# Performance work log

Measured on AMD Instinct MI355X. Metric: run time of the kernel, lower is better.

The kernel has to match this reference:

```python
import jax
import jax.numpy as jnp
from jax import lax

D_MODEL = 1024
BATCH = 16
SEQ = 256
DEPTH = 2
DEC_BATCH = 2
DEC_SEQ = 2048
PAST_LEN = 256

GRID_W = 64
HEAD_DIM = 64
NA_HEADS = 6
NA_WIN_ROWS = 8
NA_WIN_COLS = 16
ML_HEADS = 4
ML_CHUNK = 64
GQA_HEADS = 6
GQA_KV_HEADS = 2
Q_BLOCK = 128
ROPE_THETA = 10000.0
N_EXPERTS = 16
EC_CAPACITY = 2
EXPERT_HIDDEN = 2816
NORM_EPS = 1e-6
NA_W = NA_HEADS * HEAD_DIM
ML_W = ML_HEADS * HEAD_DIM
GQA_W = GQA_HEADS * HEAD_DIM
GQA_KV_W = GQA_KV_HEADS * HEAD_DIM
MIX_W = NA_W + ML_W + GQA_W
N_GATES = 4 * ML_HEADS
PROJ_SIZES = (NA_W, NA_W, NA_W, ML_W, ML_W, ML_W, ML_W, N_GATES, GQA_W, GQA_KV_W, GQA_KV_W)
PROJ_W = 3 * NA_W + 4 * ML_W + N_GATES + GQA_W + 2 * GQA_KV_W
DEEPNORM_ALPHA = (2 * DEPTH) ** 0.25
DEEPNORM_BETA = (8 * DEPTH) ** -0.25
ATTN_SCALE = HEAD_DIM ** -0.5
F32 = jnp.float32


def layer_norm(x, g, b):
    xf = x.astype(F32)
    mu = jnp.mean(xf, -1, keepdims=True)
    var = jnp.mean(jnp.square(xf - mu), -1, keepdims=True)
    return ((xf - mu) * lax.rsqrt(var + NORM_EPS) * g + b).astype(x.dtype)


def rms_norm(x, g):
    xf = x.astype(F32)
    return (xf * lax.rsqrt(jnp.mean(xf * xf, -1, keepdims=True) + NORM_EPS) * g).astype(x.dtype)


def adaln_modulation(cond, ada_w, ada_b):
    m = jax.nn.silu(cond) @ ada_w + ada_b
    return jnp.split(m, 6, axis=-1)


def modulate(x, shift, scale):
    return x * (1.0 + scale[:, None, :]) + shift[:, None, :]


def heads(a):
    return a.reshape(*a.shape[:-1], a.shape[-1] // HEAD_DIM, HEAD_DIM)


def split_projection(z):
    parts, start = [], 0
    for size in PROJ_SIZES:
        parts.append(z[..., start:start + size])
        start += size
    return parts


def axial_rope(n_tokens):
    t = jnp.arange(n_tokens)
    row = (t // GRID_W).astype(F32)
    col = (t % GRID_W).astype(F32)
    half = HEAD_DIM // 2
    inv = ROPE_THETA ** (-jnp.arange(0, half, 2, dtype=F32) / half)
    ang_r = row[:, None] * inv
    ang_c = col[:, None] * inv
    ang = jnp.concatenate([ang_r, ang_r, ang_c, ang_c], -1)
    return jnp.cos(ang), jnp.sin(ang)


def rotate_half(x):
    x1, x2 = jnp.split(x, 2, -1)
    return jnp.concatenate([-x2, x1], -1)


def apply_axial_rope(x, cos, sin):
    xf = x.astype(F32)
    xr, xc = jnp.split(xf, 2, -1)
    rot = jnp.concatenate([rotate_half(xr), rotate_half(xc)], -1)
    return (xf * cos[:, None, :] + rot * sin[:, None, :]).astype(x.dtype)


def dense_attention(q, k, v):
    B, S, Hq, d = q.shape
    Hk = k.shape[2]
    qg = q.reshape(B, S, Hk, Hq // Hk, d)
    s = jnp.einsum('bqhgd,bkhd->bhgqk', qg, k).astype(F32) * ATTN_SCALE
    p = jax.nn.softmax(s, -1).astype(v.dtype)
    o = jnp.einsum('bhgqk,bkhd->bqhgd', p, v)
    return o.reshape(B, S, Hq * d)


def neighbourhood_attention(q, k, v, rpb, ctx_k, ctx_v):
    B, L, H, d = q.shape
    rows = L // GRID_W
    kr = min(NA_WIN_ROWS, rows)
    kc = NA_WIN_COLS
    r = jnp.arange(rows)
    row_start = jnp.clip(r - kr // 2, 0, rows - kr)
    row_idx = row_start[:, None] + jnp.arange(kr)
    cq = jnp.arange(GRID_W)
    col_start = jnp.clip(cq - kc // 2, 0, GRID_W - kc)
    ck = jnp.arange(GRID_W)
    in_win = (ck[None, :] >= col_start[:, None]) & (ck[None, :] < col_start[:, None] + kc)
    dr = row_idx - r[:, None]
    dc = jnp.clip(ck[None, :] - cq[:, None], -(kc - 1), kc - 1)
    bias = rpb[:, dr[:, None, :, None] + NA_WIN_ROWS - 1, dc[None, :, None, :] + NA_WIN_COLS - 1]
    bias = jnp.transpose(bias, (1, 2, 0, 3, 4)).astype(F32)
    qg = q.reshape(B, rows, GRID_W, H, d)
    kg = k.reshape(B, rows, GRID_W, H, d)[:, row_idx]
    vg = v.reshape(B, rows, GRID_W, H, d)[:, row_idx]
    s_loc = jnp.einsum('brwhd,brjkhd->brwhjk', qg, kg).astype(F32) * ATTN_SCALE + bias[None]
    s_loc = jnp.where(in_win[None, None, :, None, None, :], s_loc, -jnp.inf)
    s_ctx = jnp.einsum('brwhd,bphd->brwhp', qg, ctx_k).astype(F32) * ATTN_SCALE
    n_loc = kr * GRID_W
    s = jnp.concatenate([s_loc.reshape(B, rows, GRID_W, H, n_loc), s_ctx], -1)
    p = jax.nn.softmax(s, -1).astype(v.dtype)
    p_loc = p[..., :n_loc].reshape(B, rows, GRID_W, H, kr, GRID_W)
    p_ctx = p[..., n_loc:]
    o = jnp.einsum('brwhjk,brjkhd->brwhd', p_loc, vg) + jnp.einsum('brwhp,bphd->brwhd', p_ctx, ctx_v)
    return o.reshape(B, L, H * d)


def gqa_latent(q, k, v, ctx_k, ctx_v):
    B, L, Hq, d = q.shape
    Hk = k.shape[2]
    keys = jnp.concatenate([ctx_k, k], 1)
    vals = jnp.concatenate([ctx_v, v], 1)
    qb = q.reshape(B, L // Q_BLOCK, Q_BLOCK, Hk, Hq // Hk, d).transpose(1, 0, 2, 3, 4, 5)

    def block(qi):
        s = jnp.einsum('bqhgd,bkhd->bhgqk', qi, keys).astype(F32) * ATTN_SCALE
        p = jax.nn.softmax(s, -1).astype(vals.dtype)
        return jnp.einsum('bhgqk,bkhd->bqhgd', p, vals)

    o = lax.map(block, qb)
    return o.transpose(1, 0, 2, 3, 4, 5).reshape(B, L, Hq * d)


def mlstm_chunked(q, k, v, log_i, log_f, c0, n0, m0):
    B, H, L, d = q.shape
    T = ML_CHUNK
    nc = L // T

    def to_chunks(a):
        return jnp.moveaxis(a.reshape(B, H, nc, T, *a.shape[3:]), 2, 0)

    xs = tuple(to_chunks(a) for a in (q, k, v, log_i, log_f))
    causal = jnp.tril(jnp.ones((T, T), bool))

    def step(carry, inp):
        c, n, m = carry
        qc, kc, vc, ic, fc = inp
        b = jnp.cumsum(fc, -1)
        dmat = b[..., :, None] - b[..., None, :] + ic[..., None, :]
        dmat = jnp.where(causal, dmat, -jnp.inf)
        m_inter = b + m[..., None]
        m_j = jnp.maximum(m_inter, jnp.max(dmat, -1))
        w = jnp.exp(dmat - m_j[..., None])
        decay = jnp.exp(m_inter - m_j)
        qk = jnp.einsum('bhjd,bhsd->bhjs', qc, kc) * w
        num = decay[..., None] * jnp.einsum('bhjk,bhkv->bhjv', qc, c) + jnp.einsum('bhjs,bhsv->bhjv', qk, vc)
        den = decay * jnp.einsum('bhjk,bhk->bhj', qc, n) + jnp.sum(qk, -1)
        h = num / jnp.maximum(jnp.abs(den), jnp.exp(-m_j))[..., None]
        b_last = b[..., -1]
        g = b_last[..., None] - b + ic
        m_new = jnp.maximum(b_last + m, jnp.max(g, -1))
        ws = jnp.exp(g - m_new[..., None])
        d_last = jnp.exp(b_last + m - m_new)
        c_new = d_last[..., None, None] * c + jnp.einsum('bhs,bhsk,bhsv->bhkv', ws, kc, vc)
        n_new = d_last[..., None] * n + jnp.einsum('bhs,bhsk->bhk', ws, kc)
        return (c_new, n_new, m_new), h

    (c, n, m), h = lax.scan(step, (c0, n0, m0), xs)
    h = jnp.moveaxis(h, 0, 2).reshape(B, H, L, d)
    return h, c, n, m


def mlstm_mix(ml, norm_g, c0, n0, m0):
    q, k, v, o, g = ml
    gi_f, gf_f, gi_b, gf_b = [jnp.swapaxes(a, 1, 2) for a in jnp.split(g.astype(F32), 4, -1)]
    c0, n0, m0 = c0.astype(F32), n0.astype(F32), m0.astype(F32)
    h_f, cf, nf, mf = mlstm_chunked(q, k, v, gi_f, jax.nn.log_sigmoid(gf_f), c0[:, 0], n0[:, 0], m0[:, 0])
    flip = lambda a: jnp.flip(a, 2)
    h_b, cb, nb, mb = mlstm_chunked(flip(q), flip(k), flip(v), flip(gi_b), jax.nn.log_sigmoid(flip(gf_b)),
                                    c0[:, 1], n0[:, 1], m0[:, 1])
    h = h_f + flip(h_b)
    mu = jnp.mean(h, -1, keepdims=True)
    var = jnp.mean(jnp.square(h - mu), -1, keepdims=True)
    h = (h - mu) * lax.rsqrt(var + NORM_EPS)
    B, H, L, d = h.shape
    h = jnp.swapaxes(h, 1, 2).reshape(B, L, H * d) * norm_g
    out = (h * jax.nn.sigmoid(o.astype(F32))).astype(o.dtype)
    return out, (jnp.stack([cf, cb], 1), jnp.stack([nf, nb], 1), jnp.stack([mf, mb], 1))


def mixer_inputs(h, w_in, b_gate, qk_norm_g):
    z = h @ w_in
    na_q, na_k, na_v, ml_q, ml_k, ml_v, ml_o, ml_g, gq_q, gq_k, gq_v = split_projection(z)
    to_bhld = lambda a: jnp.swapaxes(heads(a), 1, 2).astype(F32)
    na = (heads(na_q), heads(na_k), heads(na_v))
    ml = (to_bhld(ml_q), to_bhld(ml_k) * ATTN_SCALE, to_bhld(ml_v), ml_o, ml_g + b_gate)
    gq = (rms_norm(heads(gq_q), qk_norm_g[0]), rms_norm(heads(gq_k), qk_norm_g[1]), heads(gq_v))
    return na, ml, gq


def context_mixers(h, w_in, b_gate, qk_norm_g, ml_norm_g):
    na, ml, gq = mixer_inputs(h, w_in, b_gate, qk_norm_g)
    B = h.shape[0]
    zc = jnp.zeros((B, 2, ML_HEADS, HEAD_DIM, HEAD_DIM), F32)
    zn = jnp.zeros((B, 2, ML_HEADS, HEAD_DIM), F32)
    zm = jnp.zeros((B, 2, ML_HEADS), F32)
    out_a = dense_attention(*na)
    out_b, (sc, sn, sm) = mlstm_mix(ml, ml_norm_g, zc, zn, zm)
    out_c = dense_attention(*gq)
    mixed = jnp.concatenate([out_a, out_b, out_c], -1)
    return mixed, (na[1], na[2], gq[1], gq[2], sc, sn, sm)


def latent_mixers(h, w_in, b_gate, qk_norm_g, ml_norm_g, rpb, ck_a, cv_a, ck_c, cv_c, sc, sn, sm):
    na, ml, gq = mixer_inputs(h, w_in, b_gate, qk_norm_g)
    out_a = neighbourhood_attention(na[0], na[1], na[2], rpb, ck_a, cv_a)
    out_b, _ = mlstm_mix(ml, ml_norm_g, sc, sn, sm)
    cos, sin = axial_rope(h.shape[1])
    out_c = gqa_latent(apply_axial_rope(gq[0], cos, sin), apply_axial_rope(gq[1], cos, sin), gq[2], ck_c, cv_c)
    return jnp.concatenate([out_a, out_b, out_c], -1)


def expert_choice_ffn(x, router_w, w_gate, w_up, w_down):
    n = x.shape[0]
    cap = EC_CAPACITY * n // N_EXPERTS
    aff = jax.nn.softmax((x @ router_w).astype(F32), -1)
    g, idx = lax.top_k(aff.T, cap)
    xe = x[idx]
    hid = jax.nn.silu(jnp.einsum('ecd,edf->ecf', xe, w_gate)) * jnp.einsum('ecd,edf->ecf', xe, w_up)
# ... rest of the reference not shown
```

## Files before the change

### kernel.hip

```cpp
#ifndef EMU
#include <hip/hip_runtime.h>
#define DEV __device__ __forceinline__
#else
#define DEV static inline __attribute__((always_inline))
#endif
#include <stdint.h>
#include <stddef.h>

#ifndef CFG_D
#define CFG_D 1024
#define CFG_BATCH 16
#define CFG_SEQ 256
#define CFG_DEC_BATCH 2
#define CFG_DEC_SEQ 2048
#define CFG_PAST 256
#define CFG_EH 2816
#endif
constexpr int D = CFG_D, BATCH = CFG_BATCH, SEQ = CFG_SEQ, DEC_BATCH = CFG_DEC_BATCH, DEC_SEQ = CFG_DEC_SEQ, PAST = CFG_PAST, EH = CFG_EH;
constexpr int DEPTH = 2, HD = 64, NAH = 6, MLH = 4, GQH = 6, GQKV = 2, NEXP = 16, GRIDW = 64;
constexpr int NP = BATCH * SEQ, NS = DEC_BATCH * DEC_SEQ, NT = NP + NS, NCOND = 1 + DEC_BATCH;
constexpr int PROJ_W = 2832, MIXW = 1024;
constexpr int CAP_P = SEQ / 8, CAP_S = DEC_SEQ / 8, SLOTS = BATCH * CAP_P + DEC_BATCH * CAP_S;
constexpr int ROWS = DEC_SEQ / GRIDW, KR = ROWS < 8 ? ROWS : 8, KC = 16;
constexpr int NCH_P = SEQ / 64, NCH_S = DEC_SEQ / 64;
// ... 14 lines not shown
enum { I_XP = 0, I_XS, I_C, I_CNAK, I_CNAV, I_CGQK, I_CGQV, I_SC, I_SN, I_SM, I_CCTX, I_ADAW, I_ADAB, I_WIN, I_BGATE, I_WOUT, I_RPB, I_QKG, I_MLG,
       I_LNG, I_LNB, I_RW, I_WG, I_WU, I_WD, N_IN };

constexpr size_t O_YP = 0;
constexpr size_t O_YS = O_YP + (size_t)NP * D;
constexpr size_t O_NAK = O_YS + (size_t)NS * D;
constexpr size_t O_NAV = O_NAK + (size_t)BATCH * DEPTH * SEQ * NAH * HD;
constexpr size_t O_GQK = O_NAV + (size_t)BATCH * DEPTH * SEQ * NAH * HD;
constexpr size_t O_GQV = O_GQK + (size_t)BATCH * DEPTH * SEQ * GQKV * HD;
constexpr size_t O_MC = O_GQV + (size_t)BATCH * DEPTH * SEQ * GQKV * HD;
constexpr size_t O_MN = O_MC + (size_t)BATCH * DEPTH * 2 * MLH * HD * HD;
constexpr size_t O_MM = O_MN + (size_t)BATCH * DEPTH * 2 * MLH * HD;
constexpr size_t O_END = O_MM + (size_t)BATCH * DEPTH * 2 * MLH;

constexpr size_t al256(size_t x) { return (x + 255) & ~(size_t)255; }
constexpr size_t WS_BAR = 0;
constexpr size_t WS_BAR_BYTES = 32768;
constexpr size_t WS_MODS = WS_BAR + WS_BAR_BYTES;
constexpr size_t WS_ROPE = al256(WS_MODS + (size_t)DEPTH * NCOND * 6 * D * 4);
constexpr size_t WS_CNAK = al256(WS_ROPE + 64 * 16 * 2 * 4);
constexpr size_t WS_CNAV = al256(WS_CNAK + (size_t)DEC_BATCH * DEPTH * PAST * NAH * HD * 2);
constexpr size_t WS_CGQK = al256(WS_CNAV + (size_t)DEC_BATCH * DEPTH * PAST * NAH * HD * 2);
constexpr size_t WS_CGQV = al256(WS_CGQK + (size_t)DEC_BATCH * DEPTH * PAST * GQKV * HD * 2);
constexpr size_t WS_XBUF = al256(WS_CGQV + (size_t)DEC_BATCH * DEPTH * PAST * GQKV * HD * 2);
constexpr size_t WS_HMOD = al256(WS_XBUF + (size_t)NT * D * 4);
constexpr size_t WS_GATES = al256(WS_HMOD + (size_t)NT * D * 2);
constexpr size_t WS_NAQ = al256(WS_GATES + (size_t)NT * 16 * 4);
constexpr size_t WS_NAK = al256(WS_NAQ + (size_t)NT * 384 * 2);
constexpr size_t WS_NAV = al256(WS_NAK + (size_t)NT * 384 * 2);
constexpr size_t WS_MLQ = al256(WS_NAV + (size_t)NT * 384 * 2);
constexpr size_t WS_MLK = al256(WS_MLQ + (size_t)NT * 256 * 2);
constexpr size_t WS_MLV = al256(WS_MLK + (size_t)NT * 256 * 2);
constexpr size_t WS_MLO = al256(WS_MLV + (size_t)NT * 256 * 2);
constexpr size_t WS_GQQ = al256(WS_MLO + (size_t)NT * 256 * 2);
constexpr size_t WS_GQK = al256(WS_GQQ + (size_t)NT * 384 * 2);
constexpr size_t WS_GQV = al256(WS_GQK + (size_t)NT * 128 * 2);
constexpr size_t WS_MIXED = al256(WS_GQV + (size_t)NT * 128 * 2);
constexpr size_t WS_U = al256(WS_MIXED + (size_t)NT * MIXW * 2);
constexpr size_t WS_X1 = al256(WS_U + (size_t)NT * D * 4);
constexpr size_t WS_H2 = al256(WS_X1 + (size_t)NT * D * 4);
constexpr size_t WS_AFF = al256(WS_H2 + (size_t)NT * D * 2);
constexpr size_t WS_IDX = al256(WS_AFF + (size_t)NT * 16 * 4);
constexpr size_t WS_GSEL = al256(WS_IDX + (size_t)NEXP * SLOTS * 4);
constexpr size_t WS_TOKSLOT = al256(WS_GSEL + (size_t)NEXP * SLOTS * 4);
constexpr size_t WS_HID = al256(WS_TOKSLOT + (size_t)NT * 16 * 4);
constexpr size_t WS_YE = al256(WS_HID + (size_t)NEXP * SLOTS * EH * 2);
constexpr int MLSUM_STRIDE = 4096 + 64 + 64;
constexpr int N_MLSUM = (BATCH * NCH_P + DEC_BATCH * NCH_S) * MLH * 2;
constexpr size_t WS_MLSUM = al256(WS_YE + (size_t)NEXP * SLOTS * D * 2);
constexpr int PART_STRIDE = 256 * 64 + 512;
constexpr int N_PART = DEC_BATCH * GQH * (DEC_SEQ / 256) * 2;
constexpr size_t WS_PART = al256(WS_MLSUM + (size_t)N_MLSUM * MLSUM_STRIDE * 4);
constexpr size_t WS_TOTAL = al256(WS_PART + (size_t)N_PART * PART_STRIDE * 4);

struct Params {
    const float* in[N_IN];
    float* out;
    char* ws;
    int ph0, ph1;
};

DEV float bf2f(bf16_t s) { unsigned u = ((unsigned)s) << 16; return __builtin_bit_cast(float, u); }
DEV bf16_t f2bf(float f) {
#ifdef EMU
    unsigned u = __builtin_bit_cast(unsigned, f); u += 0x7fffu + ((u >> 16) & 1u); return (bf16_t)(u >> 16);
#else
    return __builtin_bit_cast(bf16_t, (__bf16)f);
#endif
}
DEV unsigned pack2(float a, float b) {
#ifdef EMU
    return (unsigned)f2bf(a) | ((unsigned)f2bf(b) << 16);
#else
    typedef __bf16 b2 __attribute__((ext_vector_type(2))); b2 r; r[0] = (__bf16)a; r[1] = (__bf16)b; return __builtin_bit_cast(unsigned, r);
#endif
}
DEV float fexp(float x) {
#ifdef EMU
    return expf(x);
#else
    return __expf(x);
#endif
}
DEV float sigmoidf_(float x) { return 1.f / (1.f + fexp(-x)); }
DEV float siluf_(float x) { return x / (1.f + fexp(-x)); }
DEV float logsigmoidf_(float x) { return fminf(x, 0.f) - log1pf(expf(-fabsf(x))); }
DEV f16v mfma32(s8v a, s8v b, f16v c) {
#ifdef EMU
    return emu_mfma_32x32x16_bf16(a, b, c);
#else
    typedef __bf16 bf8 __attribute__((ext_vector_type(8)));
    return __builtin_amdgcn_mfma_f32_32x32x16_bf16(__builtin_bit_cast(bf8, a), __builtin_bit_cast(bf8, b), c, 0, 0, 0);
#endif
}
DEV s4v lds_tr16(const void* p) {
#ifdef EMU
    return emu_ds_read_tr16_b64(p);
#else
    typedef s4v __attribute__((address_space(3))) * lp;
    return __builtin_amdgcn_ds_read_tr16_b64_v4i16((lp)(p));
#endif
}
#ifdef EMU
DEV float wave_sum(float v) { for (int m = 32; m >= 1; m >>= 1) v += __shfl_xor(v, m); return v; }
#else
template <int CTRL, int RM> DEV float dpp_f(float v) { return __builtin_bit_cast(float, __builtin_amdgcn_update_dpp(0, __builtin_bit_cast(int, v), CTRL, RM, 0xF, false)); }
DEV float wave_sum(float v) {
    v += dpp_f<0xB1, 0xF>(v); v += dpp_f<0x4E, 0xF>(v); v += dpp_f<0x141, 0xF>(v); v += dpp_f<0x140, 0xF>(v);
    v += dpp_f<0x142, 0xA>(v); v += dpp_f<0x143, 0xC>(v);
    return __builtin_bit_cast(float, __builtin_amdgcn_readlane(__builtin_bit_cast(int, v), 63));
}
#endif
DEV float wave_max(float v) { for (int m = 32; m >= 1; m >>= 1) v = fmaxf(v, __shfl_xor(v, m)); return v; }
DEV f16v f16zero() { f16v z; for (int i = 0; i < 16; ++i) z[i] = 0.f; return z; }

#ifdef EMU
#define VGPR_PIN(x) do {} while (0)
#define SGPR_PIN(x) do {} while (0)
#define SCHED_FENCE() do {} while (0)
#define CFENCE() do {} while (0)
#else
#define SCHED_FENCE() __builtin_amdgcn_sched_barrier(0)
#define SGPR_PIN(x) asm volatile("" : "+s"(x))
#define VGPR_PIN(x) asm volatile("" : "+v"(x))
#define CFENCE() asm volatile("" ::: "memory")
#endif
#ifdef EMU
DEV int get_tid() { return (int)threadIdx.x; }
#else
DEV int get_tid() { int t = threadIdx.x; asm volatile("" : "+v"(t)); return t; }
#endif
struct UnitIter { int i, end, step; };
DEV UnitIter unit_iter(int NU) {
    const int G = (int)gridDim.x, b = (int)blockIdx.x;
    UnitIter it;
#ifndef XCD_MODE
#define XCD_MODE 0
#endif
    if ((G & 7) == 0 && (NU & 7) == 0) { const int W = G >> 3, x = XCD_MODE ? b / W : b & 7, j = XCD_MODE ? b % W : b >> 3, C = NU >> 3; it.i = x * C + j; it.end = (x + 1) * C; it.step = W; }
    else { it.i = b; it.end = NU; it.step = G; }
    return it;
}
DEV int tok_cond(int t) { return t < NP ? 0 : 1 + (t - NP) / DEC_SEQ; }

#ifndef EMU
#define XB_TMO      128
#define XB_XCNT(j)  (256  + 64 * (j))
#define XB_XSUB(j)  (1280 + 64 * (j))
#define XB_XGEN(j)  (2304 + 64 * (j))
#define XB_TOP      3328
#define XB_TOPGEN   3392
#define XCD_BAR_WORDS 3456
#define XB_SPIN_CAP (1u << 20)
#define LAS __attribute__((address_space(3)))
__device__ __forceinline__ unsigned xb_ld(unsigned* p)              { return __hip_atomic_load(p, __ATOMIC_RELAXED, __HIP_MEMORY_SCOPE_AGENT); }
__device__ __forceinline__ unsigned xb_add(unsigned* p, unsigned v) { return __hip_atomic_fetch_add(p, v, __ATOMIC_RELAXED, __HIP_MEMORY_SCOPE_AGENT); }
__device__ __forceinline__ unsigned xb_xcc_id() { return (unsigned)__builtin_amdgcn_s_getreg((3 << 11) | 20) & 0xFu; }
#define XB_SPIN(cond, bar) do { unsigned _sp = 0; while (cond) { __builtin_amdgcn_s_sleep(1); \
    if ((++_sp & 255u) == 0u) { if (xb_ld(&(bar)[XB_TMO])) break; if (_sp > XB_SPIN_CAP) { atomicAdd(&(bar)[XB_TMO], 1u); break; } } } } while (0)
struct XcdBarrier { unsigned* bar; unsigned x; volatile LAS unsigned* st; };
__device__ __forceinline__ XcdBarrier xcd_barrier_post(unsigned* bar, volatile LAS unsigned* st) {
    XcdBarrier b; b.bar = bar; b.x = xb_xcc_id(); b.st = st;
    if (threadIdx.x == 0) (void)xb_add(&bar[XB_XCNT(b.x)], 1u);
    return b;
}
__device__ __forceinline__ void xcd_barrier_complete(unsigned* bar, unsigned x, unsigned& nloc, unsigned& nx) {
    const unsigned G = gridDim.x * gridDim.y * gridDim.z;
    unsigned sum, cnt, mine, sp = 0u;
// ... 311 lines not shown
            const float rstd = 1.f / sqrtf(wave_sum(q) * (1.f / D) + EPS);
            float* dst = (MODE == 1) ? (float*)(p.ws + WS_X1) + (size_t)t * D
                       : (l == DEPTH) ? (t < NP ? p.out + O_YP + (size_t)t * D : p.out + O_YS + (size_t)(t - NP) * D) : (float*)(p.ws + WS_XBUF) + (size_t)t * D;
#pragma unroll
            for (int j = 0; j < EPL; ++j) { v[j] = (v[j] - mu) * rstd * g[j] + bb[j]; dst[lane + 64 * j] = v[j]; }
        }
        if (MODE == 1 || l < DEPTH) {
            const float* sh = mods + ((size_t)l * NCOND + cnd) * 6 * D + (MODE == 1 ? 3 * D : 0); const float* sc = sh + D;
            bf16_t* hb = (bf16_t*)(p.ws + (MODE == 1 ? WS_H2 : WS_HMOD)) + (size_t)t * D;
            {
                float s1[EPL], s0[EPL];
#pragma unroll
                for (int j = 0; j < EPL; ++j) { s1[j] = sc[lane + 64 * j]; s0[j] = sh[lane + 64 * j]; }
#pragma unroll
                for (int j = 0; j < EPL; ++j) { v[j] = v[j] * (1.f + s1[j]) + s0[j]; hb[lane + 64 * j] = f2bf(v[j]); }
            }
            CFENCE();
            float a16[16];
#pragma unroll
            for (int e = 0; e < 16; ++e) a16[e] = 0.f;
#pragma unroll
            for (int j = 0; j < EPL; ++j) {
                const float hv = v[j];
                const float* wr = W16 + (lane + 64 * j) * W16ROW;
#pragma unroll
                for (int q = 0; q < 4; ++q) { const f4v w4 = *(const f4v*)(wr + 4 * q); a16[4 * q] += hv * w4[0]; a16[4 * q + 1] += hv * w4[1]; a16[4 * q + 2] += hv * w4[2]; a16[4 * q + 3] += hv * w4[3]; }
                if (j & 1) CFENCE();
            }
            float mine = -1e30f;
#pragma unroll
            for (int e = 0; e < 16; ++e) { const float sm = wave_sum(a16[e]); if (lane == e) mine = sm; }
            if (MODE == 0) {
                if (lane < 16) ((float*)(p.ws + WS_GATES))[(size_t)t * 16 + lane] = mine + p.in[I_BGATE][l * 16 + lane];
            } else {
                float mx = mine;
                for (int m = 8; m >= 1; m >>= 1) mx = fmaxf(mx, __shfl_xor(mx, m));
                const float ex = lane < 16 ? expf(mine - mx) : 0.f;
                float sm = ex;
                for (int m = 8; m >= 1; m >>= 1) sm += __shfl_xor(sm, m);
                if (lane < 16) ((float*)(p.ws + WS_AFF))[(size_t)t * 16 + lane] = ex / sm;
            }
        }
    }
}

template <int NPL>
DEV void topk_wave(const Params& p, int tb, int cap, int sbase, int e, int lane) {
    const float* aff = (const float*)(p.ws + WS_AFF);
    int* idx = (int*)(p.ws + WS_IDX); float* gsel = (float*)(p.ws + WS_GSEL); int* tokslot = (int*)(p.ws + WS_TOKSLOT);
    unsigned bits[NPL];
#pragma unroll
    for (int i = 0; i < NPL; ++i) bits[i] = __builtin_bit_cast(unsigned, aff[(size_t)(tb + lane + 64 * i) * 16 + e]);
    unsigned T = 0u;
    for (int b = 30; b >= 0; --b) {
        const unsigned cand = T | (1u << b);
        int cnt = 0;
#pragma unroll
        for (int i = 0; i < NPL; ++i) cnt += __popcll(__ballot(bits[i] >= cand));
        if (cnt >= cap) T = cand;
    }
    int ngt = 0;
#pragma unroll
    for (int i = 0; i < NPL; ++i) ngt += __popcll(__ballot(bits[i] > T));
    int need_eq = cap - ngt, run = 0;
    const unsigned long long lt = (1ull << lane) - 1ull;
#pragma unroll
    for (int i = 0; i < NPL; ++i) {
        const bool eq = bits[i] == T;
        const unsigned long long meq = __ballot(eq);
        const int eqrank = __popcll(meq & lt);
        const bool sel = bits[i] > T || (eq && eqrank < need_eq);
        const unsigned long long ms = __ballot(sel);
        const int t = tb + lane + 64 * i;
        if (sel) { const int slot = sbase + run + __popcll(ms & lt); idx[e * SLOTS + slot] = t; gsel[e * SLOTS + slot] = __builtin_bit_cast(float, bits[i]); tokslot[(size_t)t * 16 + e] = slot; }
        else tokslot[(size_t)t * 16 + e] = -1;
        run += __popcll(ms);
        const int neq = __popcll(meq); need_eq -= neq < need_eq ? neq : need_eq;
    }
}
DEV void phase_topk(const Params& p, char* smem) {
    (void)smem;
    const int tid = get_tid(), lane = tid & 63;
    constexpr int US = DEC_BATCH * NEXP, UP = BATCH * NEXP;
    const int gw = blockIdx.x * 8 + (tid >> 6), nw = gridDim.x * 8;
    for (int u = gw; u < US + UP; u += nw) {
        if (u < US) { const int b = u / NEXP, e = u % NEXP; topk_wave<DEC_SEQ / 64>(p, NP + b * DEC_SEQ, CAP_S, BATCH * CAP_P + b * CAP_S, e, lane); }
        else { const int uu = u - US; const int b = uu / NEXP, e = uu % NEXP; topk_wave<SEQ / 64>(p, b * SEQ, CAP_P, b * CAP_P, e, lane); }
    }
}

DEV void store_head_f32(float* dst_f32, const f16v& v0, const f16v& v1, int h) {
#pragma unroll
    for (int ft = 0; ft < 2; ++ft) {
        const f16v& v = ft ? v1 : v0;
#pragma unroll
        for (int g = 0; g < 4; ++g) { f4v o; o[0] = v[4 * g]; o[1] = v[4 * g + 1]; o[2] = v[4 * g + 2]; o[3] = v[4 * g + 3]; *(f4v*)(dst_f32 + ft * 32 + 8 * g + 4 * h) = o; }
    }
}
template <int VAR>
DEV void phase_inproj(const Params& p, char* smem, int l) {
    constexpr int NJ = 22, NU = (NT / 256) * NJ;
    const int tid = get_tid(), lane = tid & 63, wave = tid >> 6, wm = wave & 3, wn = wave >> 2, h = lane >> 5, l31 = lane & 31;
    const bf16_t* hmod = (const bf16_t*)(p.ws + WS_HMOD);
    const float* rope = (const float*)(p.ws + WS_ROPE);
    constexpr int NMB = NT / 256, RPX = (NMB % 8 == 0) ? NMB / 8 : NMB;
    const UnitIter it = unit_iter(NU);
    for (int u = it.i; u < it.end; u += it.step) {
        const int mb = (u / (RPX * NJ)) * RPX + u % RPX, j = (u / RPX) % NJ;
        const int colbase = j < 17 ? 128 * j : 2192 + 128 * (j - 17);
        const unsigned ao = ((unsigned)(mb * 256 + (tid >> 3)) * D + (tid & 7) * 8) * 2;
        const unsigned bvo = (unsigned)(colbase + 4 * (tid & 31)) * 4 + (unsigned)(tid >> 5) * (PROJ_W * 4);
        const unsigned blds = (unsigned)(tid >> 5) * 320u + (unsigned)(tid & 31) * 8u;
        gemm_tile<2, VAR>(smem, make_rsrc(hmod), ao, ao + 128u * D, ao + 256u * D, ao + 384u * D, make_rsrc(p.in[I_WIN] + (size_t)l * D * PROJ_W), bvo, blds, PROJ_W * 4, D, [&](f16v (&acc)[2][2]) {
            int lane_e = lane; VGPR_PIN(lane_e); const int lane = lane_e, l31 = lane_e & 31, h = lane_e >> 5; (void)l31; (void)h;
            const int cb = colbase + wn * 64;
            char* stg = wave_stage_ptr(smem, wave);
            const int t0 = mb * 256 + wm * 64;
            const bool isP = t0 < NP;
            bf16_t* dstb; size_t dstride;
            int f32out = 0, fhead = 0, fheads = 0; size_t fbase = 0;
            int mode = 0;
            if (cb < 1152) {
                const int seg = cb / 384, head = (cb % 384) / 64;
                dstb = (bf16_t*)(p.ws + (seg == 0 ? WS_NAQ : seg == 1 ? WS_NAK : WS_NAV)) + (size_t)t0 * 384 + head * 64; dstride = 384;
                if (seg >= 1 && isP) { f32out = 1; fbase = seg == 1 ? O_NAK : O_NAV; fhead = head; fheads = NAH; }
            } else if (cb < 2176) {
                const int seg = (cb - 1152) / 256, head = ((cb - 1152) % 256) / 64;
                dstb = (bf16_t*)(p.ws + (seg == 0 ? WS_MLQ : seg == 1 ? WS_MLK : seg == 2 ? WS_MLV : WS_MLO)) + (size_t)t0 * 256 + head * 64; dstride = 256;
                mode = seg == 1 ? 1 : 0;
            } else {
                const int c2 = cb - 2192;
                if (c2 < 384) { dstb = (bf16_t*)(p.ws + WS_GQQ) + (size_t)t0 * 384 + (c2 / 64) * 64; dstride = 384; mode = 2; }
                else if (c2 < 512) { const int head = (c2 - 384) / 64; dstb = (bf16_t*)(p.ws + WS_GQK) + (size_t)t0 * 128 + head * 64; dstride = 128; mode = 3;
                                     if (isP) { f32out = 1; fbase = O_GQK; fhead = head; fheads = GQKV; } }
                else { const int head = (c2 - 512) / 64; dstb = (bf16_t*)(p.ws + WS_GQV) + (size_t)t0 * 128 + head * 64; dstride = 128;
                       if (isP) { f32out = 1; fbase = O_GQV; fhead = head; fheads = GQKV; } }
            }
#pragma unroll
            for (int tt = 0; tt < 2; ++tt) {
                const int t = t0 + tt * 32 + l31;
                f16v v0 = acc[0][tt], v1 = acc[1][tt];
                if (mode == 1) { v0 *= ATT_SCALE; v1 *= ATT_SCALE; }
                if (mode >= 2) {
                    float ss = 0.f;
#pragma unroll
                    for (int r = 0; r < 16; ++r) ss += v0[r] * v0[r] + v1[r] * v1[r];
                    ss += __shfl_xor(ss, 32);
                    const float rn = 1.f / sqrtf(ss * (1.f / 64.f) + EPS);
                    const float* gq = p.in[I_QKG] + ((size_t)l * 2 + (mode == 2 ? 0 : 1)) * 64;
#pragma unroll
                    for (int r = 0; r < 16; ++r) {
                        const int d = (r & 3) + 8 * (r >> 2) + 4 * h;
                        v0[r] *= rn * gq[d]; v1[r] *= rn * gq[32 + d];
                    }
                }
                if (f32out) { const int bP = t / SEQ, sP = t % SEQ; store_head_f32(p.out + fbase + ((((size_t)bP * DEPTH + l) * SEQ + sP) * fheads + fhead) * 64, v0, v1, h); }
                if (mode >= 2 && !isP) {
                    const int pos = (t - NP) % DEC_SEQ, prow = pos / GRIDW, pcol = pos % GRIDW;
#pragma unroll
                    for (int rr = 0; rr < 8; ++rr) {
                        const int fi = (rr & 3) + 8 * ((rr >> 2) & 1) + 4 * h;
                        const float c0 = rope[(prow * 16 + fi) * 2], s0 = rope[(prow * 16 + fi) * 2 + 1];
                        const float c1 = rope[(pcol * 16 + fi) * 2], s1 = rope[(pcol * 16 + fi) * 2 + 1];
                        const float a_lo = v0[rr], a_hi = v0[rr + 8]; v0[rr] = a_lo * c0 - a_hi * s0; v0[rr + 8] = a_hi * c0 + a_lo * s0;
                        const float b_lo = v1[rr], b_hi = v1[rr + 8]; v1[rr] = b_lo * c1 - b_hi * s1; v1[rr + 8] = b_hi * c1 + b_lo * s1;
                    }
                }
// ... 255 lines not shown
    const int tb = (grp == 0 ? b * SEQ : NP + b * DEC_SEQ) + c * 64;
    const float* gates = (const float*)(p.ws + WS_GATES);
    if (wave == 0) {
        const float* gr = gates + (size_t)(tb + lane) * 16;
        const float i_f = gr[head], lf_f = logsigmoidf_(gr[4 + head]), i_b = gr[8 + head], lf_b = logsigmoidf_(gr[12 + head]);
        const float pf = lane_prefix_sum(lf_f, lane), pb = lane_prefix_sum(lf_b, lane);
        const float tot_f = __shfl(pf, 63), tot_b = __shfl(pb, 63);
        const float g_f = (tot_f - pf) + i_f, g_b = (pb - lf_b) + i_b;
        const float G_f = wave_max(g_f), G_b = wave_max(g_b);
        wsS[lane] = expf(g_f - G_f); wsS[64 + lane] = expf(g_b - G_b);
        if (lane == 0) { scal[0] = tot_f; scal[1] = tot_b; scal[2] = G_f; scal[3] = G_b; }
    }
    __syncthreads();
    {
        const int tau = tid >> 3, ch = tid & 7;
        const u4v kv = *(const u4v*)((const bf16_t*)(p.ws + WS_MLK) + (size_t)(tb + tau) * 256 + head * 64 + ch * 8);
        const u4v vv = *(const u4v*)((const bf16_t*)(p.ws + WS_MLV) + (size_t)(tb + tau) * 256 + head * 64 + ch * 8);
        const float wf = wsS[tau], wb = wsS[64 + tau];
#pragma unroll
        for (int j = 0; j < 8; ++j) {
            const bf16_t kb = (bf16_t)(kv[j >> 1] >> (16 * (j & 1))), vb = (bf16_t)(vv[j >> 1] >> (16 * (j & 1)));
            const int dim = ch * 8 + j; const float kf = bf2f(kb);
            *(bf16_t*)(KT + dim * LROW + tau * 2) = f2bf(kf * wf);
            *(bf16_t*)(KT + ATT_TILE + dim * LROW + tau * 2) = f2bf(kf * wb);
            *(bf16_t*)(VT + dim * LROW + tau * 2) = vb;
        }
    }
    __syncthreads();
    float* sum = (float*)(p.ws + WS_MLSUM);
    const int sidx = ml_sidx(grp, b, head, c);
    {
        const int dir = wave >> 2, mi = (wave >> 1) & 1, ni = wave & 1;
        f16v acc = f16zero();
#pragma unroll
        for (int s = 0; s < 4; ++s) {
            const s8v af = *(const s8v*)(KT + dir * ATT_TILE + (mi * 32 + l31) * LROW + (16 * s + 8 * h) * 2);
            const s8v bf = *(const s8v*)(VT + (ni * 32 + l31) * LROW + (16 * s + 8 * h) * 2);
            acc = mfma32(af, bf, acc);
        }
        float* U = sum + (size_t)(sidx * 2 + dir) * MLSUM_STRIDE;
#pragma unroll
        for (int r = 0; r < 16; ++r) U[(mi * 32 + (r & 3) + 8 * (r >> 2) + 4 * h) * 64 + ni * 32 + l31] = acc[r];
    }
    if (tid < 128) {
        const int dir = tid >> 6, kd = tid & 63;
        float s = 0.f;
        for (int tau = 0; tau < 64; ++tau) s += bf2f(*(const bf16_t*)(KT + dir * ATT_TILE + kd * LROW + tau * 2));
        float* E = sum + (size_t)(sidx * 2 + dir) * MLSUM_STRIDE;
        E[4096 + kd] = s;
        if (kd == 0) { E[4160] = scal[dir]; E[4161] = scal[2 + dir]; }
    }
    __syncthreads();
}

DEV void mlstm_output_unit(const Params& p, char* smem, int l, int grp, int b, int head, int c) {
    const int tid = get_tid(), lane = tid & 63, wave = tid >> 6, h = lane >> 5, l31 = lane & 31;
    const int nc = grp ? NCH_S : NCH_P;
    char* Qs = smem;
    char* Ks = smem + 2 * ATT_TILE;
    char* VT = smem + 4 * ATT_TILE;
    char* CT = smem + 6 * ATT_TILE;
    char* QK = smem + 8 * ATT_TILE;
    float* hS = (float*)(smem + 10 * ATT_TILE);
    float* vec = hS + 2 * 64 * 68;
    float* aS = vec; float* MjS = vec + 128; float* bS = vec + 256; float* nS = vec + 384; float* denp = vec + 512; float* qnS = vec + 768; float* scal = vec + 896;
    const int tb = (grp == 0 ? b * SEQ : NP + b * DEC_SEQ) + c * 64;
    const float* sum = (const float*)(p.ws + WS_MLSUM);
#pragma unroll
    for (int dir = 0; dir < 2; ++dir) {
        float C[8], nst = 0.f, m;
        if (grp == 0) {
#pragma unroll
            for (int i = 0; i < 8; ++i) C[i] = 0.f;
            m = 0.f;
        } else {
            const size_t sb = (((size_t)b * DEPTH + l) * 2 + dir) * MLH + head;
#pragma unroll
            for (int i = 0; i < 8; ++i) C[i] = p.in[I_SC][sb * 4096 + tid + 512 * i];
            if (tid < 64) nst = p.in[I_SN][sb * 64 + tid];
            m = p.in[I_SM][sb];
        }
        const int nsteps = dir == 0 ? c : nc - 1 - c;
        const bool fin = (grp == 0) && (dir == 0 ? c == nc - 1 : c == 0);
        for (int st = 0; st < nsteps + (fin ? 1 : 0); ++st) {
            const int cc = dir == 0 ? st : nc - 1 - st;
            const float* E = sum + (size_t)(ml_sidx(grp, b, head, cc) * 2 + dir) * MLSUM_STRIDE;
            if (st == nsteps) {
#pragma unroll
                for (int i = 0; i < 8; ++i) { const int e = tid + 512 * i; *(bf16_t*)(CT + dir * ATT_TILE + (e & 63) * LROW + (e >> 6) * 2) = f2bf(C[i]); }
                if (tid < 64) nS[dir * 64 + tid] = nst;
                if (tid == 0) scal[dir] = m;
            }
            const float A = E[4160], G = E[4161];
            const float m_new = fmaxf(A + m, G);
            const float sc = expf(A + m - m_new), su = expf(G - m_new);
#pragma unroll
            for (int i = 0; i < 8; ++i) C[i] = sc * C[i] + su * E[tid + 512 * i];
            if (tid < 64) nst = sc * nst + su * E[4096 + tid];
            m = m_new;
        }
        if (!fin) {
#pragma unroll
            for (int i = 0; i < 8; ++i) { const int e = tid + 512 * i; *(bf16_t*)(CT + dir * ATT_TILE + (e & 63) * LROW + (e >> 6) * 2) = f2bf(C[i]); }
            if (tid < 64) nS[dir * 64 + tid] = nst;
            if (tid == 0) scal[dir] = m;
        } else {
            const size_t ob = (((size_t)b * DEPTH + l) * 2 + dir) * MLH + head;
#pragma unroll
            for (int i = 0; i < 8; ++i) p.out[O_MC + ob * 4096 + tid + 512 * i] = C[i];
            if (tid < 64) p.out[O_MN + ob * 64 + tid] = nst;
            if (tid == 0) p.out[O_MM + ob] = m;
        }
    }
    {
        const int row = tid >> 3, ch = tid & 7;
#pragma unroll
        for (int dir = 0; dir < 2; ++dir) {
            const int tok = tb + (dir ? 63 - row : row);
            const size_t off = (size_t)tok * 256 + head * 64 + ch * 8;
            *(u4v*)(Qs + dir * ATT_TILE + row * LROW + ch * 16) = *(const u4v*)((const bf16_t*)(p.ws + WS_MLQ) + off);
            *(u4v*)(Ks + dir * ATT_TILE + row * LROW + ch * 16) = *(const u4v*)((const bf16_t*)(p.ws + WS_MLK) + off);
            const u4v vv = *(const u4v*)((const bf16_t*)(p.ws + WS_MLV) + off);
#pragma unroll
            for (int j = 0; j < 8; ++j) *(bf16_t*)(VT + dir * ATT_TILE + (ch * 8 + j) * LROW + row * 2) = (bf16_t)(vv[j >> 1] >> (16 * (j & 1)));
        }
    }
    __syncthreads();
    if (wave < 2) {
        const int dir = wave;
        const float* gr = (const float*)(p.ws + WS_GATES) + (size_t)(tb + (dir ? 63 - lane : lane)) * 16;
        const float ig = gr[dir * 8 + head], lf = logsigmoidf_(gr[dir * 8 + 4 + head]);
        const float bj = lane_prefix_sum(lf, lane);
        const float a = ig - bj;
        const float Pj = lane_prefix_max(a, lane);
        aS[dir * 64 + lane] = a; bS[dir * 64 + lane] = bj; MjS[dir * 64 + lane] = fmaxf(scal[dir], Pj);
    } else if (wave < 4) {
        const int dir = wave - 2;
        float s = 0.f;
        for (int k = 0; k < 64; ++k) s += bf2f(*(const bf16_t*)(Qs + dir * ATT_TILE + lane * LROW + k * 2)) * nS[dir * 64 + k];
        qnS[dir * 64 + lane] = s;
    }
    __syncthreads();
    const int dir = wave >> 2, rt = (wave >> 1) & 1, jt = wave & 1;
    const int j = jt * 32 + l31;
    const float Mj = MjS[dir * 64 + j];
    {
        f16v acc = f16zero();
#pragma unroll
        for (int s4 = 0; s4 < 4; ++s4) {
            const s8v af = *(const s8v*)(Ks + dir * ATT_TILE + (rt * 32 + l31) * LROW + (16 * s4 + 8 * h) * 2);
            const s8v bf = *(const s8v*)(Qs + dir * ATT_TILE + j * LROW + (16 * s4 + 8 * h) * 2);
            acc = mfma32(af, bf, acc);
        }
        float dsum = 0.f;
#pragma unroll
        for (int g = 0; g < 4; ++g) {
            float o[4];
#pragma unroll
            for (int q = 0; q < 4; ++q) {
                const int s = rt * 32 + 8 * g + 4 * h + q;
                const float w = s <= j ? expf(aS[dir * 64 + s] - Mj) : 0.f;
                o[q] = acc[4 * g + q] * w; dsum += o[q];
            }
            u2v pk; pk[0] = pack2(o[0], o[1]); pk[1] = pack2(o[2], o[3]);
            *(u2v*)(QK + dir * ATT_TILE + j * LROW + (rt * 32 + 8 * g + 4 * h) * 2) = pk;
        }
        dsum += __shfl_xor(dsum, 32);
        if (h == 0) denp[(dir * 2 + rt) * 64 + j] = dsum;
    }
    __syncthreads();
    {
        const float mst = scal[dir];
        const float decay = expf(mst - Mj);
        f16v acc = f16zero();
#pragma unroll
        for (int s4 = 0; s4 < 4; ++s4) {
            const s8v af = *(const s8v*)(CT + dir * ATT_TILE + (rt * 32 + l31) * LROW + (16 * s4 + 8 * h) * 2);
            const s8v bf = *(const s8v*)(Qs + dir * ATT_TILE + j * LROW + (16 * s4 + 8 * h) * 2);
            acc = mfma32(af, bf, acc);
        }
        acc *= decay;
#pragma unroll
        for (int s4 = 0; s4 < 4; ++s4) {
            const s8v af = *(const s8v*)(VT + dir * ATT_TILE + (rt * 32 + l31) * LROW + (16 * s4 + 8 * h) * 2);
            const s8v bf = *(const s8v*)(QK + dir * ATT_TILE + j * LROW + (16 * s4 + 8 * h) * 2);
            acc = mfma32(af, bf, acc);
        }
        const float den = decay * qnS[dir * 64 + j] + denp[(dir * 2) * 64 + j] + denp[(dir * 2 + 1) * 64 + j];
        const float dn = fmaxf(fabsf(den), expf(-(bS[dir * 64 + j] + Mj)));
        const float inv = 1.f / dn;
#pragma unroll
        for (int g = 0; g < 4; ++g) { f4v o; o[0] = acc[4 * g] * inv; o[1] = acc[4 * g + 1] * inv; o[2] = acc[4 * g + 2] * inv; o[3] = acc[4 * g + 3] * inv;
            *(f4v*)(hS + (dir * 64 + j) * 68 + rt * 32 + 8 * g + 4 * h) = o; }
    }
// ... 247 lines not shown
```

Before: 1.540 ms.

## Parallelise mLSTM chunk-state scan coefficients, use fast reciprocal, spread topk waves

The sequential mLSTM inter-chunk recurrence is replaced by a closed form. Each lane computes one step's decay through a wave prefix sum and a running max, and the state then becomes a weighted sum of chunk summaries with no per-step exp or max on the critical path. Sigmoid and SiLU now use a hardware reciprocal instead of a division. The topk phase interleaves wave-to-unit assignment across blocks so that work spreads over more blocks. The closed form changes the order of floating-point operations, and it assumes nsteps never exceeds 64 lanes.

```diff
diff --git a/kernel.hip b/kernel.hip
--- a/kernel.hip
+++ b/kernel.hip
@@ -120,8 +120,15 @@
     return __expf(x);
 #endif
 }
-DEV float sigmoidf_(float x) { return 1.f / (1.f + fexp(-x)); }
-DEV float siluf_(float x) { return x / (1.f + fexp(-x)); }
+DEV float frcp(float x) {
+#ifdef EMU
+    return 1.f / x;
+#else
+    return __builtin_amdgcn_rcpf(x);
+#endif
+}
+DEV float sigmoidf_(float x) { return frcp(1.f + fexp(-x)); }
+DEV float siluf_(float x) { return x * frcp(1.f + fexp(-x)); }
 DEV float logsigmoidf_(float x) { return fminf(x, 0.f) - log1pf(expf(-fabsf(x))); }
 DEV f16v mfma32(s8v a, s8v b, f16v c) {
 #ifdef EMU
@@ -599,7 +606,7 @@
     (void)smem;
     const int tid = get_tid(), lane = tid & 63;
     constexpr int US = DEC_BATCH * NEXP, UP = BATCH * NEXP;
-    const int gw = blockIdx.x * 8 + (tid >> 6), nw = gridDim.x * 8;
+    const int gw = blockIdx.x + gridDim.x * (tid >> 6), nw = gridDim.x * 8;
     for (int u = gw; u < US + UP; u += nw) {
         if (u < US) { const int b = u / NEXP, e = u % NEXP; topk_wave<DEC_SEQ / 64>(p, NP + b * DEC_SEQ, CAP_S, BATCH * CAP_P + b * CAP_S, e, lane); }
         else { const int uu = u - US; const int b = uu / NEXP, e = uu % NEXP; topk_wave<SEQ / 64>(p, b * SEQ, CAP_P, b * CAP_P, e, lane); }
@@ -1021,34 +1028,42 @@
         }
         const int nsteps = dir == 0 ? c : nc - 1 - c;
         const bool fin = (grp == 0) && (dir == 0 ? c == nc - 1 : c == 0);
-        for (int st = 0; st < nsteps + (fin ? 1 : 0); ++st) {
-            const int cc = dir == 0 ? st : nc - 1 - st;
-            const float* E = sum + (size_t)(ml_sidx(grp, b, head, cc) * 2 + dir) * MLSUM_STRIDE;
-            if (st == nsteps) {
-#pragma unroll
-                for (int i = 0; i < 8; ++i) { const int e = tid + 512 * i; *(bf16_t*)(CT + dir * ATT_TILE + (e & 63) * LROW + (e >> 6) * 2) = f2bf(C[i]); }
-                if (tid < 64) nS[dir * 64 + tid] = nst;
-                if (tid == 0) scal[dir] = m;
-            }
+        {
+            float A = 0.f, G = -1e30f;
+            if (lane < nsteps) { const float* E = sum + (size_t)(ml_sidx(grp, b, head, dir == 0 ? lane : nc - 1 - lane) * 2 + dir) * MLSUM_STRIDE; A = E[4160]; G = E[4161]; }
+            const float P = lane_prefix_sum(A, lane);
+            const float T = __shfl(P, 63);
+            const float ev = lane < nsteps ? G + (T - P) : -1e30f;
+            const float mc = fmaxf(m + T, wave_max(ev));
+            const float coef = lane < nsteps ? expf(ev - mc) : 0.f;
+            const float coef0 = expf(m + T - mc);
+#pragma unroll
+            for (int i = 0; i < 8; ++i) C[i] *= coef0;
+            nst *= coef0;
+#pragma unroll 4
+            for (int st = 0; st < nsteps; ++st) {
+                const float* E = sum + (size_t)(ml_sidx(grp, b, head, dir == 0 ? st : nc - 1 - st) * 2 + dir) * MLSUM_STRIDE;
+                const float cf = __shfl(coef, st);
+#pragma unroll
+                for (int i = 0; i < 8; ++i) C[i] += cf * E[tid + 512 * i];
+                if (tid < 64) nst += cf * E[4096 + tid];
+            }
+            m = mc;
+        }
+#pragma unroll
+        for (int i = 0; i < 8; ++i) { const int e = tid + 512 * i; *(bf16_t*)(CT + dir * ATT_TILE + (e & 63) * LROW + (e >> 6) * 2) = f2bf(C[i]); }
+        if (tid < 64) nS[dir * 64 + tid] = nst;
+        if (tid == 0) scal[dir] = m;
+        if (fin) {
+            const float* E = sum + (size_t)(ml_sidx(grp, b, head, c) * 2 + dir) * MLSUM_STRIDE;
             const float A = E[4160], G = E[4161];
             const float m_new = fmaxf(A + m, G);
             const float sc = expf(A + m - m_new), su = expf(G - m_new);
-#pragma unroll
-            for (int i = 0; i < 8; ++i) C[i] = sc * C[i] + su * E[tid + 512 * i];
-            if (tid < 64) nst = sc * nst + su * E[4096 + tid];
-            m = m_new;
-        }
-        if (!fin) {
-#pragma unroll
-            for (int i = 0; i < 8; ++i) { const int e = tid + 512 * i; *(bf16_t*)(CT + dir * ATT_TILE + (e & 63) * LROW + (e >> 6) * 2) = f2bf(C[i]); }
-            if (tid < 64) nS[dir * 64 + tid] = nst;
-            if (tid == 0) scal[dir] = m;
-        } else {
             const size_t ob = (((size_t)b * DEPTH + l) * 2 + dir) * MLH + head;
 #pragma unroll
-            for (int i = 0; i < 8; ++i) p.out[O_MC + ob * 4096 + tid + 512 * i] = C[i];
-            if (tid < 64) p.out[O_MN + ob * 64 + tid] = nst;
-            if (tid == 0) p.out[O_MM + ob] = m;
+            for (int i = 0; i < 8; ++i) p.out[O_MC + ob * 4096 + tid + 512 * i] = sc * C[i] + su * E[tid + 512 * i];
+            if (tid < 64) p.out[O_MN + ob * 64 + tid] = sc * nst + su * E[4096 + tid];
+            if (tid == 0) p.out[O_MM + ob] = m_new;
         }
     }
     {
```

Measured after the change: 1.514 ms. No clear change (-1.7%).
